# Performance work log

Hardware: AMD Instinct MI355X
Metric: run time of the kernel (lower is better)

Reference implementation:

```python
"""One inference step of a 2-layer interleaved hybrid decoder: HGRN2 (layer 0) / chunked gMLP (layer 1).

Each layer is a single widened mixer sub-layer with DeepNorm post-LayerNorm:
    x <- LayerNorm(ALPHA * x + mixer(x)),  ALPHA = (2*DEPTH)**0.25.
Layer i uses mixer (i mod 2): 0 -> HGRN2 gated linear recurrence with state expansion,
1 -> chunked (128-position) causal spatial-gating MLP.

Inputs:
  x_prompt   (BATCH, SEQ, D_MODEL)           new sequences, positions 0..SEQ-1
  x_sample   (DEC_BATCH, DEC_SEQ, D_MODEL)   new tokens at positions PAST_LEN..PAST_LEN+DEC_SEQ-1
  state_hgrn (N_A_LAYERS, DEC_BATCH, N_HEADS_A, HEAD_K, HEAD_V)  recurrent HGRN2 state after PAST_LEN tokens
  weights (see setup_inputs)
Outputs (tuple):
  y_prompt          (BATCH, SEQ, D_MODEL)
  y_sample          (DEC_BATCH, DEC_SEQ, D_MODEL)
  new_hgrn_prompt   (N_A_LAYERS, BATCH, N_HEADS_A, HEAD_K, HEAD_V)      final HGRN2 state of the prompts
  new_hgrn_sample   (N_A_LAYERS, DEC_BATCH, N_HEADS_A, HEAD_K, HEAD_V)  updated HGRN2 state of the samples
  new_chunk_v_sample(N_B_LAYERS, DEC_BATCH, DEC_SEQ, E_B)             normalised v rows opening a new 128-chunk
"""
import jax, jax.numpy as jnp
from jax import lax

D_MODEL = 1024
BATCH = 8
SEQ = 2048
DEPTH = 2
DEC_BATCH = 128
DEC_SEQ = 4

EXPAND = 2
E_A = EXPAND * D_MODEL
HEAD_K = 128
N_HEADS_A = E_A // HEAD_K
HEAD_V = E_A // N_HEADS_A
CHUNK_A = 64
E_B = EXPAND * D_MODEL
CHUNK_B = 128
GROUP_B = 128
N_GROUPS_B = E_B // GROUP_B
N_A_LAYERS = (DEPTH + 1) // 2
N_B_LAYERS = DEPTH // 2
ALPHA = (2 * DEPTH) ** 0.25
BETA = (8 * DEPTH) ** -0.25
LN_EPS = 1e-5


def layer_norm(x, g, b):
    xf = x.astype(jnp.float32)
    mu = jnp.mean(xf, axis=-1, keepdims=True)
    var = jnp.mean(jnp.square(xf - mu), axis=-1, keepdims=True)
    y = (xf - mu) * lax.rsqrt(var + LN_EPS) * g.astype(jnp.float32) + b.astype(jnp.float32)
    return y.astype(x.dtype)


def hgrn2_recurrence(q, log_f, v, s0):
    """S_t = diag(f_t) S_{t-1} + (1 - f_t) v_t^T ; o_t = S_t^T q_t, evaluated chunkwise (exact per token).
    q, log_f: (B, L, H, K); v: (B, L, H, V); s0: (B, H, K, V). Returns o (B, L, H, V), S_L (B, H, K, V)."""
    bsz, seq_len, n_heads, _ = q.shape
    pad = (-seq_len) % CHUNK_A
    n_chunks = (seq_len + pad) // CHUNK_A

    def to_chunks(t):
        t = jnp.pad(t.astype(jnp.float32), ((0, 0), (0, pad), (0, 0), (0, 0)))
        return t.reshape(bsz, n_chunks, CHUNK_A, n_heads, t.shape[-1]).transpose(1, 0, 3, 2, 4)

    qc, lfc, vc = to_chunks(q), to_chunks(log_f), to_chunks(v)
    causal = jnp.tril(jnp.ones((CHUNK_A, CHUNK_A), dtype=bool))

    def step(s, inp):
        qn, lfn, vn = inp
        kn = -jnp.expm1(lfn)
        cum = jnp.cumsum(lfn, axis=2)
        cum_last = cum[:, :, -1:, :]
        q_dec = qn * jnp.exp(cum)
        k_inv = kn * jnp.exp(-cum)
        scores = jnp.where(causal, jnp.einsum('bhtk,bhsk->bhts', q_dec, k_inv), 0.0)
        o = jnp.einsum('bhts,bhsv->bhtv', scores, vn) + jnp.einsum('bhtk,bhkv->bhtv', q_dec, s)
        k_end = kn * jnp.exp(cum_last - cum)
        s_new = jnp.exp(cum_last[:, :, 0, :])[..., None] * s + jnp.einsum('bhsk,bhsv->bhkv', k_end, vn)
        return s_new, o

    s_final, o = lax.scan(step, s0.astype(jnp.float32), (qc, lfc, vc))
    o = o.transpose(1, 0, 3, 2, 4).reshape(bsz, n_chunks * CHUNK_A, n_heads, -1)[:, :seq_len]
    return o, s_final


def hgrn2_branch(x, s0, w_in, lb, gnorm, w_out):
    """x: (B, L, D); s0: (B, H, K, V); lb: (H*K,) forget lower bound. Returns (B, L, D), new state."""
    bsz, seq_len, _ = x.shape
    proj = x @ w_in
    q, f_logit, i_in, gate = jnp.split(proj, 4, axis=-1)
    q = jax.nn.silu(q).reshape(bsz, seq_len, N_HEADS_A, HEAD_K)
    log_f = jnp.logaddexp(jnp.log(lb), jnp.log1p(-lb) + jax.nn.log_sigmoid(f_logit.astype(jnp.float32)))
    log_f = log_f.reshape(bsz, seq_len, N_HEADS_A, HEAD_K)
    v = i_in.reshape(bsz, seq_len, N_HEADS_A, HEAD_V)
    o, s_new = hgrn2_recurrence(q, log_f, v, s0)
    o = o * lax.rsqrt(jnp.mean(jnp.square(o), axis=-1, keepdims=True) + LN_EPS)
    o = o * gnorm.astype(jnp.float32).reshape(N_HEADS_A, HEAD_V)
    o = o.reshape(bsz, seq_len, E_A).astype(x.dtype) * jax.nn.silu(gate)
    return o @ w_out, s_new.astype(s0.dtype)


def chunk_gmlp_branch(x, w_in, lnv_g, lnv_b, w_s, b_s, w_out):
    """Chunked causal spatial gating: u * (tril(W_s) v + b) * silu(z); chunks of CHUNK_B start at positions
    that are multiples of 128. x: (B, L, D). Returns (B, L, D) and the normalised v rows (B, L, E_B)."""
    bsz, seq_len, _ = x.shape
    proj = x @ w_in
    u, v = jnp.split(jax.nn.gelu(proj[..., :2 * E_B]), 2, axis=-1)
    z = proj[..., 2 * E_B:]
    v = layer_norm(v, lnv_g, lnv_b)
    pad = (-seq_len) % CHUNK_B
    n_chunks = (seq_len + pad) // CHUNK_B
    vc = jnp.pad(v, ((0, 0), (0, pad), (0, 0))).reshape(bsz, n_chunks, CHUNK_B, N_GROUPS_B, GROUP_B)
    w_causal = jnp.where(jnp.tril(jnp.ones((CHUNK_B, CHUNK_B), dtype=bool)), w_s, 0.0)
    mixed = jnp.einsum('gts,bnsgc->bntgc', w_causal, vc) + b_s.T[None, None, :, :, None]
    mixed = mixed.reshape(bsz, n_chunks * CHUNK_B, E_B)[:, :seq_len]
    out = u * mixed * jax.nn.silu(z)
    return out @ w_out, v


def setup_inputs(seed: int = 0) -> dict:
    key = jax.random.key(seed)
    ks = jax.random.split(key, 16)
    nrm = jax.random.normal
    f32 = jnp.float32
    return {
        "x_prompt": nrm(ks[0], (BATCH, SEQ, D_MODEL), f32),
        "x_sample": nrm(ks[1], (DEC_BATCH, DEC_SEQ, D_MODEL), f32),
        "state_hgrn": 0.5 * nrm(ks[2], (N_A_LAYERS, DEC_BATCH, N_HEADS_A, HEAD_K, HEAD_V), f32),
        "w_in_a": nrm(ks[3], (N_A_LAYERS, D_MODEL, 4 * E_A), f32) * D_MODEL ** -0.5,
        "lb_logits_a": 0.1 * nrm(ks[4], (N_A_LAYERS + 1, N_HEADS_A * HEAD_K), f32),
        "gnorm_a": 1.0 + 0.02 * nrm(ks[5], (N_A_LAYERS, E_A), f32),
        "w_out_a": nrm(ks[6], (N_A_LAYERS, E_A, D_MODEL), f32) * (E_A ** -0.5 * BETA),
        "w_in_b": nrm(ks[7], (N_B_LAYERS, D_MODEL, 3 * E_B), f32) * D_MODEL ** -0.5,
        "lnv_g_b": 1.0 + 0.02 * nrm(ks[8], (N_B_LAYERS, E_B), f32),
        "lnv_b_b": 0.02 * nrm(ks[9], (N_B_LAYERS, E_B), f32),
        "w_s_b": nrm(ks[10], (N_B_LAYERS, N_GROUPS_B, CHUNK_B, CHUNK_B), f32) * CHUNK_B ** -0.5,
        "b_s_b": 1.0 + 0.02 * nrm(ks[11], (N_B_LAYERS, N_GROUPS_B, CHUNK_B), f32),
        "w_out_b": nrm(ks[12], (N_B_LAYERS, E_B, D_MODEL), f32) * (E_B ** -0.5 * BETA),
        "ln_g": 1.0 + 0.02 * nrm(ks[13], (DEPTH, D_MODEL), f32),
        "ln_b": 0.02 * nrm(ks[14], (DEPTH, D_MODEL), f32),
    }


def reference(x_prompt, x_sample, state_hgrn, w_in_a, lb_logits_a, gnorm_a, w_out_a, w_in_b, lnv_g_b,
              lnv_b_b, w_s_b, b_s_b, w_out_b, ln_g, ln_b):
    lb_all = jnp.cumsum(jax.nn.softmax(lb_logits_a.astype(jnp.float32), axis=0), axis=0)
    hp, hs = x_prompt, x_sample
    hgrn_prompt, hgrn_sample, chunk_v_sample = [], [], []
    for layer in range(DEPTH):
        j = layer // 2
        if layer % 2 == 0:
            s_zero = jnp.zeros((hp.shape[0], N_HEADS_A, HEAD_K, HEAD_V), state_hgrn.dtype)
            dp, sp = hgrn2_branch(hp, s_zero, w_in_a[j], lb_all[j], gnorm_a[j], w_out_a[j])
            ds, ss = hgrn2_branch(hs, state_hgrn[j], w_in_a[j], lb_all[j], gnorm_a[j], w_out_a[j])
            hgrn_prompt.append(sp)
            hgrn_sample.append(ss)
        else:
            dp, _ = chunk_gmlp_branch(hp, w_in_b[j], lnv_g_b[j], lnv_b_b[j], w_s_b[j], b_s_b[j], w_out_b[j])
            ds, vs = chunk_gmlp_branch(hs, w_in_b[j], lnv_g_b[j], lnv_b_b[j], w_s_b[j], b_s_b[j], w_out_b[j])
            chunk_v_sample.append(vs)
        hp = layer_norm(ALPHA * hp + dp, ln_g[layer], ln_b[layer])
        hs = layer_norm(ALPHA * hs + ds, ln_g[layer], ln_b[layer])
    return (hp, hs, jnp.stack(hgrn_prompt), jnp.stack(hgrn_sample), jnp.stack(chunk_v_sample))
```

## Files before the change

kernel.hip:

```cpp
#include <hip/hip_runtime.h>
#include <hip/hip_cooperative_groups.h>
#include <cstdio>
#include <cstdint>
namespace cg = cooperative_groups;
#define MK_MULTI 0
namespace pg8 {
#define PG8_LAS __attribute__((address_space(3)))
typedef unsigned short bf16_t;
typedef short bf16x8 __attribute__((ext_vector_type(8)));
typedef float f32x4 __attribute__((ext_vector_type(4)));
typedef unsigned u32x4 __attribute__((ext_vector_type(4)));
constexpr int BM = 256, BK = 64, HALF = 128, HTB = HALF * BK * 2  , STAGE_BYTES = 8 * HTB, NXCD = 8, WGM = 8;

__host__ __device__ __forceinline__ int lds_byte(int r, int c) { const int st = (r >> 4) * 2 + (c >> 5), rr = r & 15, cc = c & 31, ob = rr * 64 + cc * 2; return st * 1024 + (ob ^ (((ob >> 9) & 1) << 5)); }
__host__ __device__ __forceinline__ void stage_rc(int b, int& R, int& C) { const int st = b / 1024, sb = b % 1024, swz = sb ^ (((sb >> 9) & 1) << 5); R = (st >> 1) * 16 + swz / 64; C = (st & 1) * 32 + (swz % 64) / 2; }
__host__ __device__ __forceinline__ int perm32(int rho) { const int n = rho >> 4, i = rho & 15; return 8 * (i >> 2) + 4 * n + (i & 3); }

struct Unit { int pm, pn; };
struct Gemm { const bf16_t* A; const bf16_t* Bt; int M, N, K; int nt = 0; };

struct StaticOrder {
    int nM, nN, nwg, G, c;
    __host__ __device__ void init(int M, int N, int G_, int c_) { nM = M / BM; nN = N / BM; nwg = nM * nN; G = G_; c = c_; }
    __host__ __device__ bool next(int i, Unit& u) const {
// ... 355 lines not shown
        }
    }
    __syncthreads();
}

struct Ptrs {
    const float *xp, *xs, *state, *w_in_a, *lb_logits, *gnorm, *w_out_a, *w_in_b, *lnv_g, *lnv_b, *w_s, *b_s, *w_out_b, *ln_g, *ln_b;
    float* out; unsigned char* ws;
};

__device__ __forceinline__ void p0_prologue(const Ptrs& P, LAS unsigned char* lds) {
    const int tid = threadIdx.x, lane = tid & 63, wave = __builtin_amdgcn_readfirstlane(tid >> 6);
    LAS float* scr = (LAS float*)(lds + wave * 16384);
    const int gw = blockIdx.x * 8 + wave, NGW = gridDim.x * 8;
    constexpr int I_A = (DM / 64) * (4 * EA / 32), I_OA = (EA / 64) * (DM / 32), I_B = (DM / 64) * (3 * EA / 32), I_OB = I_OA, NITEMS = I_A + I_OA + I_B + I_OB;
    const int n_early = (gridDim.x >= 128) ? I_A : NITEMS;
    for (int it = gw; it < n_early; it += NGW) {
        int r = it;
        if (r < I_A) { p0_transpose_item(P.w_in_a, DM, 4 * EA, (bf16*)(P.ws + WS_WINA), scr, r, lane); continue; } r -= I_A;
        if (r < I_OA) { p0_transpose_item(P.w_out_a, EA, DM, (bf16*)(P.ws + WS_WOUTA), scr, r, lane); continue; } r -= I_OA;
        if (r < I_B) { p0_transpose_item(P.w_in_b, DM, 3 * EA, (bf16*)(P.ws + WS_WINB), scr, r, lane, true); continue; } r -= I_B;
        p0_transpose_item(P.w_out_b, EA, DM, (bf16*)(P.ws + WS_WOUTB), scr, r, lane);
    }
    const size_t gtid = (size_t)blockIdx.x * 512 + tid, GT = (size_t)gridDim.x * 512;
    {
        const f32x4* xp4 = (const f32x4*)P.xp; const f32x4* xs4 = (const f32x4*)P.xs; v2u* xb = (v2u*)(P.ws + WS_XB);
        constexpr size_t NP4 = (size_t)MP * DM / 4, NT4 = (size_t)MT * DM / 4;
        for (size_t q = gtid; q < NT4; q += 4 * GT) { f32x4 v[4];
#pragma unroll
            for (int k = 0; k < 4; ++k) { size_t qq = q + k * GT; qq = qq < NT4 ? qq : NT4 - 1; v[k] = __builtin_nontemporal_load(qq < NP4 ? xp4 + qq : xs4 + (qq - NP4)); }
#pragma unroll
            for (int k = 0; k < 4; ++k) { const size_t qq = q + k * GT; if (qq < NT4) { v2u o; o.x = pkbf(v[k].x, v[k].y); o.y = pkbf(v[k].z, v[k].w); xb[qq] = o; } } }
    }
    {
        const f32x4* w4 = (const f32x4*)P.w_s; v2u* wb = (v2u*)(P.ws + WS_WSB);
        for (size_t q = gtid; q < (size_t)16 * 128 * 128 / 4; q += GT) { const int e = (int)(q * 4), s = e & 127, t = (e >> 7) & 127; const f32x4 v = w4[q];
            v2u o; o.x = pkbf(s <= t ? v.x : 0.f, s + 1 <= t ? v.y : 0.f); o.y = pkbf(s + 2 <= t ? v.z : 0.f, s + 3 <= t ? v.w : 0.f); wb[q] = o; }
    }
    if (gtid < 2048) { float* lb = (float*)(P.ws + WS_LB); lb[gtid] = 1.0f / (1.0f + expf(P.lb_logits[2048 + gtid] - P.lb_logits[gtid])); }
    if (gtid < 4) { ((unsigned*)(P.ws + WS_CTL))[64 * gtid] = 0u; }
}

__device__ __forceinline__ void p0_late_weights(const Ptrs& P, LAS unsigned char* lds, int widx, int nw) {
    const int tid = threadIdx.x, lane = tid & 63, wave = __builtin_amdgcn_readfirstlane(tid >> 6);
    LAS float* scr = (LAS float*)(lds + wave * 16384);
    constexpr int I_OA = (EA / 64) * (DM / 32), I_B = (DM / 64) * (3 * EA / 32), I_OB = I_OA, NLATE = I_OA + I_B + I_OB;
    for (int it = widx * 8 + wave; it < NLATE; it += nw * 8) {
        int r = it;
        if (r < I_OA) { p0_transpose_item(P.w_out_a, EA, DM, (bf16*)(P.ws + WS_WOUTA), scr, r, lane); continue; } r -= I_OA;
        if (r < I_B) { p0_transpose_item(P.w_in_b, DM, 3 * EA, (bf16*)(P.ws + WS_WINB), scr, r, lane, true); continue; } r -= I_B;
        p0_transpose_item(P.w_out_b, EA, DM, (bf16*)(P.ws + WS_WOUTB), scr, r, lane);
    }
}

struct OneUnit {
    pg8::Unit u0;
    __device__ __forceinline__ bool next(int i, pg8::Unit& u) const { if (i != 0) return false; u = u0; return true; }
    __device__ __forceinline__ void a_ready(const pg8::Unit&) const {}
    __device__ __forceinline__ void done(const pg8::Unit&) const {}
};
template <bool FINAL, int NR, bool PARTS = false>
__device__ __forceinline__ void ln_rows(const Ptrs& P, const f32x4* g4, const f32x4* b4, int mbase, int mstride, int mend, int lane) {
    const bf16* D = (const bf16*)(P.ws + WS_D); bf16* H1B = (bf16*)(P.ws + WS_XB);
    f32x4 v[NR][4]; float s[NR];
#pragma unroll
    for (int k = 0; k < NR; ++k) { int m = mbase + k * mstride; m = m < mend ? m : mend - 1;
        f32x4 x[4];
        if (FINAL) { const v2u* h4 = (const v2u*)(H1B + (size_t)m * DM);
#pragma unroll
            for (int j = 0; j < 4; ++j) { const v2u r = __builtin_nontemporal_load(h4 + 64 * j + lane); x[j].x = bf_lo(r.x); x[j].y = bf_hi(r.x); x[j].z = bf_lo(r.y); x[j].w = bf_hi(r.y); } }
        else { const f32x4* x4 = (const f32x4*)(m < MP ? P.xp + (size_t)m * DM : P.xs + (size_t)(m - MP) * DM);
#pragma unroll
            for (int j = 0; j < 4; ++j) x[j] = __builtin_nontemporal_load(x4 + 64 * j + lane); }
        if (PARTS) { const f32x4* d4 = (const f32x4*)(P.ws + WS_DP) + (size_t)(m - MP) * (DM / 4);
#pragma unroll
            for (int j = 0; j < 4; ++j) v[k][j] = x[j] * ALPHA + ((d4[64 * j + lane] + d4[64 * j + lane + 512 * DM / 4]) + (d4[64 * j + lane + 2 * 512 * DM / 4] + d4[64 * j + lane + 3 * 512 * DM / 4])); }
        else { const v2u* d4 = (const v2u*)(D + (size_t)m * DM);
#pragma unroll
            for (int j = 0; j < 4; ++j) { const v2u r = __builtin_nontemporal_load(d4 + 64 * j + lane); f32x4 d; d.x = bf_lo(r.x); d.y = bf_hi(r.x); d.z = bf_lo(r.y); d.w = bf_hi(r.y); v[k][j] = x[j] * ALPHA + d; } } }
#pragma unroll
    for (int k = 0; k < NR; ++k) { s[k] = 0.f;
#pragma unroll
        for (int j = 0; j < 4; ++j) s[k] += (v[k][j].x + v[k][j].y) + (v[k][j].z + v[k][j].w); }
#pragma unroll
    for (int o = 1; o < 64; o <<= 1) {
#pragma unroll
        for (int k = 0; k < NR; ++k) s[k] += __shfl_xor(s[k], o); }
#pragma unroll
    for (int k = 0; k < NR; ++k) { const float mean = s[k] * (1.0f / DM); s[k] = 0.f;
#pragma unroll
        for (int j = 0; j < 4; ++j) { v[k][j] = v[k][j] - mean; s[k] += (v[k][j].x * v[k][j].x + v[k][j].y * v[k][j].y) + (v[k][j].z * v[k][j].z + v[k][j].w * v[k][j].w); } }
#pragma unroll
    for (int o = 1; o < 64; o <<= 1) {
#pragma unroll
        for (int k = 0; k < NR; ++k) s[k] += __shfl_xor(s[k], o); }
#pragma unroll
    for (int j = 0; j < 4; ++j) { const f32x4 gg = g4[64 * j + lane], bb = b4[64 * j + lane];
#pragma unroll
        for (int k = 0; k < NR; ++k) { const int m = mbase + k * mstride; if (m < mend) { const float rstd = __builtin_amdgcn_rsqf(s[k] * (1.0f / DM) + LN_EPS); const f32x4 y = v[k][j] * rstd * gg + bb;
            if (FINAL) { __builtin_nontemporal_store(y, (f32x4*)(P.out + OUT_Y + (size_t)m * DM) + 64 * j + lane); }
            else { v2u o; o.x = pkbf(y.x, y.y); o.y = pkbf(y.z, y.w); ((v2u*)(H1B + (size_t)m * DM))[64 * j + lane] = o; } } } }
}
template <bool FINAL>
__device__ __forceinline__ void ln_phase(const Ptrs& P, LAS unsigned char* lds, int layer) {
    const int tid = threadIdx.x, lane = tid & 63, wave = tid >> 6;
    const int G = (int)gridDim.x, bx = (int)blockIdx.x;
    const f32x4* g4 = (const f32x4*)(P.ln_g + layer * DM); const f32x4* b4 = (const f32x4*)(P.ln_b + layer * DM);
    if (G <= 32) {
        for (int m = bx * 8 + wave; m < MT; m += G * 8) ln_rows<FINAL, 1>(P, g4, b4, m, 0, MT, lane);
        return;
    }
    if (bx < 32) {
        unsigned* cnt = (unsigned*)(P.ws + WS_CTL) + 64 * (2 + layer);
        const int unit = bx >> 2, ks = bx & 3;
        pg8::Gemm g{(const bf16*)(P.ws + WS_O) + ks * 512, (const bf16*)(P.ws + (FINAL ? WS_WOUTB : WS_WOUTA)) + ks * 512, MT, DM, EA, 8};
        OneUnit S; S.u0.pm = MP / 256 + (unit >> 2); S.u0.pn = unit & 3;
        pg8::EpiF32 E{(float*)(P.ws + WS_DP) + (size_t)ks * 512 * DM - (size_t)MP * DM, DM};
        pg8::gemm_phase<pg8::EpiF32, OneUnit, true, true>(lds, g, S, E);
        asm volatile("s_waitcnt vmcnt(0)" ::: "memory");
        __syncthreads();
        if (tid == 0) {
            __builtin_amdgcn_fence(__ATOMIC_RELEASE, "agent"); asm volatile("s_waitcnt vmcnt(0)" ::: "memory");
            __hip_atomic_fetch_add(cnt, 1u, __ATOMIC_RELAXED, __HIP_MEMORY_SCOPE_AGENT);
            while (__hip_atomic_load(cnt, __ATOMIC_RELAXED, __HIP_MEMORY_SCOPE_AGENT) < 32u) __builtin_amdgcn_s_sleep(4);
            __builtin_amdgcn_fence(__ATOMIC_ACQUIRE, "agent"); asm volatile("s_waitcnt vmcnt(0)" ::: "memory");
        }
        __syncthreads();
        __builtin_amdgcn_fence(__ATOMIC_ACQUIRE, "agent");
        ln_rows<FINAL, 2, true>(P, g4, b4, MP + bx * 16 + wave * 2, 1, MT, lane);
    } else {
        const int nw = (G - 32) * 8;
        for (int m = (bx - 32) * 8 + wave; m < MP; m += 3 * nw) ln_rows<FINAL, 3>(P, g4, b4, m, nw, MP, lane);
    }
}

#define MFMA16(a, b, c) __builtin_amdgcn_mfma_f32_16x16x32_bf16((a), (b), (c), 0, 0, 0)
__device__ __forceinline__ void hgrn_unit(LAS unsigned char* lds, const bf16* Q, const bf16* LF, const bf16* V, const bf16* G, bf16* O, const float* gnorm,
                                          int m0, int h, float* s_out, int nb, int ne, bool store_state) {
    const int tid = threadIdx.x, lane = tid & 63, wid = __builtin_amdgcn_readfirstlane(tid >> 6);
    const int i = lane & 15, g = lane >> 4, wq = wid & 3, hc = h * 128;
    constexpr int SQ = 136, SK = 72, nch = 32;
    LAS unsigned char* QD = lds; LAS unsigned char* KI = lds + 17408; LAS unsigned char* KET = lds + 34816; LAS unsigned char* VT = lds + 53248; LAS unsigned char* ST = lds + 71680;
    LAS float* DEC = (LAS float*)(lds + 106496); LAS float* GN = (LAS float*)(lds + 111104);
    if (tid < 128) GN[tid] = gnorm[hc + tid];
    if (wid < 4) {
        const int t0 = 16 * wid;
        v2u gq_n[8], gq_c[8], po[8];
        const bf16* gp = G + ((size_t)h * MT + (size_t)(m0 + t0 + i)) * 128 + 4 * g;
        bf16* orow = O + (size_t)(m0 + t0 + i) * 2048 + hc + 4 * g;
        bf16* prow = orow;
#define LOAD_GATE(nn) do { const int nc_ = (nn) < nch ? (nn) : nch - 1; const bf16* gb_ = gp + (size_t)nc_ * 8192; \
        _Pragma("unroll") for (int vt = 0; vt < 8; ++vt) gq_n[vt] = __builtin_nontemporal_load((const v2u*)(gb_ + 16 * vt)); } while (0)
#define STORE_PREV() do { _Pragma("unroll") for (int vt = 0; vt < 8; ++vt) *(v2u*)(prow + 16 * vt) = po[vt]; } while (0)
        LOAD_GATE(nb);
        for (int n = 0; n < ne; ++n) {
            if (n < nb) { __syncthreads(); __syncthreads(); continue; }
            int i_ = i, g_ = g; asm volatile("" : "+v"(i_), "+v"(g_));
#pragma unroll
            for (int vt = 0; vt < 8; ++vt) gq_c[vt] = gq_n[vt];
            if (n > nb) STORE_PREV();
            LOAD_GATE(n + 1);
            __syncthreads();
            {
                bf16x8 bq[4];
#pragma unroll
                for (int kk = 0; kk < 4; ++kk) bq[kk] = *(const LAS bf16x8*)(QD + ((t0 + i_) * SQ + 32 * kk + 8 * g_) * 2);
                bf16x8 pc[2];
                {
                    f32x4 sT[4];
#pragma unroll
                    for (int st = 0; st < 4; ++st) {
                        f32x4 a4 = (f32x4){0.f, 0.f, 0.f, 0.f};
#pragma unroll
                        for (int kk = 0; kk < 4; ++kk) { const bf16x8 a = *(const LAS bf16x8*)(KI + ((16 * st + i_) * SQ + 32 * kk + 8 * g_) * 2); a4 = MFMA16(a, bq[kk], a4); }
#pragma unroll
                        for (int r = 0; r < 4; ++r) if (16 * st + 4 * g_ + r > t0 + i_) a4[r] = 0.f;
                        sT[st] = a4;
                    }
#pragma unroll
                    for (int c = 0; c < 2; ++c) { v4u w; w.x = pkbf(sT[2 * c][0], sT[2 * c][1]); w.y = pkbf(sT[2 * c][2], sT[2 * c][3]); w.z = pkbf(sT[2 * c + 1][0], sT[2 * c + 1][1]); w.w = pkbf(sT[2 * c + 1][2], sT[2 * c + 1][3]);
                        pc[c] = __builtin_bit_cast(bf16x8, w); }
                }
                f32x4 oa[8]; float ss = 0.f;
#pragma unroll
                for (int vt = 0; vt < 8; ++vt) {
                    f32x4 acc = (f32x4){0.f, 0.f, 0.f, 0.f};
#pragma unroll
                    for (int c = 0; c < 2; ++c) {
                        const v2u lo = *(const LAS v2u*)(VT + ((16 * vt + i_) * SK + 32 * c + 4 * g_) * 2), hi = *(const LAS v2u*)(VT + ((16 * vt + i_) * SK + 32 * c + 16 + 4 * g_) * 2);
                        v4u w; w.x = lo.x; w.y = lo.y; w.z = hi.x; w.w = hi.y; acc = MFMA16(__builtin_bit_cast(bf16x8, w), pc[c], acc); }
#pragma unroll
                    for (int kk = 0; kk < 4; ++kk) { const bf16x8 a = *(const LAS bf16x8*)(ST + ((16 * vt + i_) * SQ + 32 * kk + 8 * g_) * 2); acc = MFMA16(a, bq[kk], acc); }
                    oa[vt] = acc; ss += (acc[0] * acc[0] + acc[1] * acc[1]) + (acc[2] * acc[2] + acc[3] * acc[3]);
                }
                ss += __shfl_xor(ss, 16); ss += __shfl_xor(ss, 32);
                const float sc = __builtin_amdgcn_rsqf(ss * (1.0f / 128.0f) + LN_EPS);
#pragma unroll
                for (int vt = 0; vt < 8; ++vt) { const v2u gg = gq_c[vt]; const f32x4 gn = *(const LAS f32x4*)(GN + 16 * vt + 4 * g_) * sc;
                    po[vt].x = pkbf(oa[vt][0] * gn[0] * bf_lo(gg.x), oa[vt][1] * gn[1] * bf_hi(gg.x)); po[vt].y = pkbf(oa[vt][2] * gn[2] * bf_lo(gg.y), oa[vt][3] * gn[3] * bf_hi(gg.y)); }
                prow = orow + (size_t)n * (64 * 2048);
            }
            __syncthreads();
        }
        STORE_PREV();
#undef STORE_PREV
#undef LOAD_GATE
    } else {
        const int cp = i, rg = g, c0 = 32 * wq + 2 * cp;
        const size_t pofs = ((size_t)h * MT + (size_t)(m0 + 16 * rg)) * 128 + c0;
        const bf16* qp = Q + pofs; const bf16* lp = LF + pofs; const bf16* vp = V + pofs;
        unsigned rq[16], rl[16], rv[16];
        unsigned sq[16], sk[16], ske0[8], ske1[8]; float det0, det1;
#define LOAD_RAW(nn) do { const int nc_ = (nn) < nch ? (nn) : nch - 1; const bf16* qb_ = qp + (size_t)nc_ * 8192; const bf16* lb_ = lp + (size_t)nc_ * 8192; const bf16* vb_ = vp + (size_t)nc_ * 8192; \
        _Pragma("unroll") for (int r = 0; r < 16; ++r) { rl[r] = *(const unsigned*)(lb_ + r * 128); rq[r] = *(const unsigned*)(qb_ + r * 128); } (void)vb_; } while (0)
#define LOAD_V(nn) do { const int nc_ = (nn) < nch ? (nn) : nch - 1; const bf16* vb_ = vp + (size_t)nc_ * 8192; _Pragma("unroll") for (int r = 0; r < 16; ++r) rv[r] = *(const unsigned*)(vb_ + r * 128); } while (0)
#define PREP_REGS() do { \
        float su0 = 0.f, su1 = 0.f; \
        _Pragma("unroll") for (int r = 0; r < 16; ++r) { const f16x2 hh = __builtin_bit_cast(f16x2, rl[r]); su0 += (float)hh.x; su1 += (float)hh.y; } \
        float off0 = 0.f, off1 = 0.f, tot0 = 0.f, tot1 = 0.f; \
        _Pragma("unroll") for (int j = 0; j < 4; ++j) { const float a_ = __shfl(su0, cpx + 16 * j), b_ = __shfl(su1, cpx + 16 * j); if (j < rgx) { off0 += a_; off1 += b_; } tot0 += a_; tot1 += b_; } \
        const float et0 = __expf(tot0), et1 = __expf(tot1); float p0 = __expf(off0), p1 = __expf(off1); det0 = et0; det1 = et1; \
        float kp0 = 0.f, kp1 = 0.f; \
        _Pragma("unroll") for (int r = 0; r < 16; ++r) { const f16x2 hh = __builtin_bit_cast(f16x2, rl[r]); const float f0 = __expf((float)hh.x), f1 = __expf((float)hh.y); \
            p0 *= f0; p1 *= f1; \
            const float ki0 = (1.0f - f0) * __builtin_amdgcn_rcpf(p0), ki1 = (1.0f - f1) * __builtin_amdgcn_rcpf(p1); const float ke0 = ki0 * et0, ke1 = ki1 * et1; \
            sq[r] = pkbf(bf_lo(rq[r]) * p0, bf_hi(rq[r]) * p1); sk[r] = pkbf(ki0, ki1); \
            if (r & 1) { ske0[r >> 1] = pkbf(kp0, ke0); ske1[r >> 1] = pkbf(kp1, ke1); } \
            kp0 = ke0; kp1 = ke1; } } while (0)
#define DUMP_REGS() do { \
        _Pragma("unroll") for (int r = 0; r < 16; ++r) { *(LAS unsigned*)(QD + ((16 * rgx + r) * SQ + c0x) * 2) = sq[r]; *(LAS unsigned*)(KI + ((16 * rgx + r) * SQ + c0x) * 2) = sk[r]; } \
        { v4u w_; w_.x = ske0[0]; w_.y = ske0[1]; w_.z = ske0[2]; w_.w = ske0[3]; *(LAS v4u*)(KET + (c0x * SK + 16 * rgx) * 2) = w_; w_.x = ske0[4]; w_.y = ske0[5]; w_.z = ske0[6]; w_.w = ske0[7]; *(LAS v4u*)(KET + (c0x * SK + 16 * rgx + 8) * 2) = w_; \
          w_.x = ske1[0]; w_.y = ske1[1]; w_.z = ske1[2]; w_.w = ske1[3]; *(LAS v4u*)(KET + ((c0x + 1) * SK + 16 * rgx) * 2) = w_; w_.x = ske1[4]; w_.y = ske1[5]; w_.z = ske1[6]; w_.w = ske1[7]; *(LAS v4u*)(KET + ((c0x + 1) * SK + 16 * rgx + 8) * 2) = w_; \
          _Pragma("unroll") for (int hh_ = 0; hh_ < 2; ++hh_) { \
            w_.x = (rv[8 * hh_ + 0] & 0xffffu) | (rv[8 * hh_ + 1] << 16); w_.y = (rv[8 * hh_ + 2] & 0xffffu) | (rv[8 * hh_ + 3] << 16); w_.z = (rv[8 * hh_ + 4] & 0xffffu) | (rv[8 * hh_ + 5] << 16); w_.w = (rv[8 * hh_ + 6] & 0xffffu) | (rv[8 * hh_ + 7] << 16); \
            *(LAS v4u*)(VT + (c0x * SK + 16 * rgx + 8 * hh_) * 2) = w_; \
            w_.x = (rv[8 * hh_ + 0] >> 16) | (rv[8 * hh_ + 1] & 0xffff0000u); w_.y = (rv[8 * hh_ + 2] >> 16) | (rv[8 * hh_ + 3] & 0xffff0000u); w_.z = (rv[8 * hh_ + 4] >> 16) | (rv[8 * hh_ + 5] & 0xffff0000u); w_.w = (rv[8 * hh_ + 6] >> 16) | (rv[8 * hh_ + 7] & 0xffff0000u); \
            *(LAS v4u*)(VT + ((c0x + 1) * SK + 16 * rgx + 8 * hh_) * 2) = w_; } } \
        if (rgx == 0) { f32x2 p_; p_.x = det0; p_.y = det1; *(LAS f32x2*)(DEC + c0x) = p_; } } while (0)
        f32x4 S[8][2];
#define WRITE_ST() do { _Pragma("unroll") for (int kt = 0; kt < 8; ++kt) _Pragma("unroll") for (int j = 0; j < 2; ++j) { v2u w_; w_.x = pkbf(S[kt][j][0], S[kt][j][1]); w_.y = pkbf(S[kt][j][2], S[kt][j][3]); \
        *(LAS v2u*)(ST + ((16 * (2 * wq + j) + i) * SQ + 16 * kt + 4 * g) * 2) = w_; } } while (0)
#pragma unroll
        for (int kt = 0; kt < 8; ++kt)
#pragma unroll
            for (int j = 0; j < 2; ++j) S[kt][j] = (f32x4){0.f, 0.f, 0.f, 0.f};
        LOAD_RAW(0); LOAD_V(0);
        WRITE_ST();
        { const int cpx = cp, rgx = rg, c0x = c0; PREP_REGS(); (void)c0x; }
        LOAD_RAW(1);
        for (int n = 0; n < ne; ++n) {
            int i_ = i, g_ = g; asm volatile("" : "+v"(i_), "+v"(g_));
            const int cpx = i_, rgx = g_, c0x = 32 * wq + 2 * i_;
            DUMP_REGS();
            asm volatile("" ::: "memory");
            LOAD_V(n + 1);
            __syncthreads();
            {
                bf16x8 bv[2][2];
#pragma unroll
                for (int j = 0; j < 2; ++j)
#pragma unroll
                    for (int c = 0; c < 2; ++c) bv[j][c] = *(const LAS bf16x8*)(VT + ((16 * (2 * wq + j) + i_) * SK + 32 * c + 8 * g_) * 2);
#pragma unroll
                for (int kt = 0; kt < 8; ++kt) {
                    const f32x4 d = *(const LAS f32x4*)(DEC + 16 * kt + 4 * g_);
                    const bf16x8 a0 = *(const LAS bf16x8*)(KET + ((16 * kt + i_) * SK + 8 * g_) * 2), a1 = *(const LAS bf16x8*)(KET + ((16 * kt + i_) * SK + 32 + 8 * g_) * 2);
#pragma unroll
                    for (int j = 0; j < 2; ++j) { f32x4 acc = S[kt][j] * d; acc = MFMA16(a0, bv[j][0], acc); acc = MFMA16(a1, bv[j][1], acc); S[kt][j] = acc; }
                }
            }
            PREP_REGS();
            LOAD_RAW(n + 2);
            __syncthreads();
            WRITE_ST();
        }
        if (store_state) {
            float* op = s_out + (4 * g) * 128 + 32 * wq + i;
#pragma unroll
            for (int kt = 0; kt < 8; ++kt) {
#pragma unroll
                for (int j = 0; j < 2; ++j)
#pragma unroll
                    for (int r = 0; r < 4; ++r) __builtin_nontemporal_store(S[kt][j][r], op + r * 128 + 16 * j);
                op += 2048; asm volatile("" : "+v"(op));
            }
        }
#undef WRITE_ST
#undef DUMP_REGS
#undef PREP_REGS
#undef LOAD_RAW
#undef LOAD_V
    }
}

__device__ __forceinline__ void hgrn_sample_units(LAS unsigned char* lds, const bf16* Q, const bf16* LF, const bf16* V, const bf16* G, bf16* O, const float* gnorm,
                                                  const float* state, float* out_hs, int su0, int stride) {
    int tid_ = threadIdx.x; asm volatile("" : "+v"(tid_));
    const int tid = tid_, lane = tid & 63, wid = tid >> 6, kr = tid >> 5, vc = tid & 31;
    LAS float* SQv = (LAS float*)lds; LAS float* SFv = SQv + 512; LAS float* SKv = SQv + 1024; LAS float* SVv = SQv + 1536; LAS float* RED = SQv + 2048;
    if (su0 >= 2048) return;
    f32x4 S[8], Sn[8]; unsigned short nq, nl, nv;
    const int tt = tid >> 7, tk = tid & 127;
#define SU_LOAD(su_) do { const int b_ = (su_) >> 4, h_ = (su_) & 15; const f32x4* sp_ = (const f32x4*)(state + (size_t)(su_) * 16384 + kr * 128 + 4 * vc); \
        _Pragma("unroll") for (int p = 0; p < 8; ++p) Sn[p] = __builtin_nontemporal_load(sp_ + p * 512); \
        const size_t idx_ = ((size_t)h_ * MT + (size_t)(MP + 4 * b_ + tt)) * 128 + tk; nq = Q[idx_]; nl = LF[idx_]; nv = V[idx_]; } while (0)
    SU_LOAD(su0);
    for (int su = su0; su < 2048; su += stride) {
        const int b = su >> 4, h = su & 15;
#pragma unroll
        for (int p = 0; p < 8; ++p) S[p] = Sn[p];
        { const float q = __builtin_bit_cast(float, (unsigned)nq << 16), v = __builtin_bit_cast(float, (unsigned)nv << 16);
          const float f = __expf((float)__builtin_bit_cast(_Float16, nl));
          SQv[tid] = q; SFv[tid] = f; SKv[tid] = 1.0f - f; SVv[tid] = v; }
        { const int sn = (su + stride) < 2048 ? (su + stride) : su; SU_LOAD(sn); }
        __syncthreads();
        f32x4 o[4];
#pragma unroll
        for (int t = 0; t < 4; ++t) {
            const f32x4 vv = *(const LAS f32x4*)(SVv + t * 128 + 4 * vc); f32x4 acc = (f32x4){0.f, 0.f, 0.f, 0.f};
#pragma unroll
            for (int p = 0; p < 8; ++p) { const int k = t * 128 + kr + 16 * p; const float f = SFv[k], kn = SKv[k], q = SQv[k]; S[p] = S[p] * f + vv * kn; acc += S[p] * q; }
            o[t] = acc;
        }
        { f32x4* op = (f32x4*)(out_hs + (size_t)su * 16384 + kr * 128 + 4 * vc);
#pragma unroll
          for (int p = 0; p < 8; ++p) __builtin_nontemporal_store(S[p], op + p * 512); }
#pragma unroll
        for (int t = 0; t < 4; ++t) { o[t].x += __shfl_xor(o[t].x, 32); o[t].y += __shfl_xor(o[t].y, 32); o[t].z += __shfl_xor(o[t].z, 32); o[t].w += __shfl_xor(o[t].w, 32); }
        if (lane < 32) {
#pragma unroll
            for (int t = 0; t < 4; ++t) *(LAS f32x4*)(RED + (wid * 4 + t) * 128 + 4 * vc) = o[t];
        }
        __syncthreads();
        if (wid < 4) {
            const int t = wid; float a0 = 0.f, a1 = 0.f;
#pragma unroll
            for (int w2 = 0; w2 < 8; ++w2) { a0 += RED[(w2 * 4 + t) * 128 + lane]; a1 += RED[(w2 * 4 + t) * 128 + lane + 64]; }
            const float ss = wave_sum(a0 * a0 + a1 * a1); const float sc = __builtin_amdgcn_rsqf(ss * (1.0f / 128.0f) + LN_EPS);
            const int row = MP + 4 * b + t; const size_t gi = ((size_t)h * MT + (size_t)row) * 128;
            const float g0 = __builtin_bit_cast(float, (unsigned)G[gi + lane] << 16), g1 = __builtin_bit_cast(float, (unsigned)G[gi + lane + 64] << 16);
            bf16* orow = O + (size_t)row * 2048 + h * 128;
            orow[lane] = (bf16)(pkbf(a0 * sc * gnorm[h * 128 + lane] * g0, 0.f) & 0xffffu); orow[lane + 64] = (bf16)(pkbf(a1 * sc * gnorm[h * 128 + lane + 64] * g1, 0.f) & 0xffffu);
        }
        __syncthreads();
    }
#undef SU_LOAD
}

__device__ __forceinline__ void hgrn_phase(const Ptrs& P, LAS unsigned char* lds, int ctr_idx) {
    const bf16* Q = (const bf16*)(P.ws + WS_Q); const bf16* LF = (const bf16*)(P.ws + WS_LF); const bf16* V = (const bf16*)(P.ws + WS_V); const bf16* G = (const bf16*)(P.ws + WS_G);
    bf16* O = (bf16*)(P.ws + WS_O);
    const int Gd = (int)gridDim.x, bx = (int)blockIdx.x;
    if (Gd >= 256) {
        constexpr int SPLIT = 16;
        if (bx < 256) { const int pu = bx & 127; const bool late = bx >= 128;
            hgrn_unit(lds, Q, LF, V, G, O, P.gnorm, (pu >> 4) * 2048, pu & 15, P.out + OUT_HP + (size_t)pu * 16384, late ? SPLIT : 0, late ? 32 : SPLIT, late); }
        if (bx < 128) hgrn_sample_units(lds, Q, LF, V, G, O, P.gnorm, P.state, P.out + OUT_HS, bx, 128);
    } else {
        const bool split = Gd > 128;
        if (!split || bx < 128) {
            for (int pu = bx; pu < 128; pu += (split ? 128 : Gd)) hgrn_unit(lds, Q, LF, V, G, O, P.gnorm, (pu >> 4) * 2048, pu & 15, P.out + OUT_HP + (size_t)pu * 16384, 0, 32, true);
        }
        if (!split || bx >= 128) { const int sid = split ? bx - 128 : bx, ns = split ? Gd - 128 : Gd; __syncthreads(); hgrn_sample_units(lds, Q, LF, V, G, O, P.gnorm, P.state, P.out + OUT_HS, sid, ns); }
    }
    (void)ctr_idx;
}

__device__ __forceinline__ void gate_phase(const Ptrs& P, LAS unsigned char* lds) {
    const int tid = threadIdx.x, lane = tid & 63, wid = __builtin_amdgcn_readfirstlane(tid >> 6);
    const int i = lane & 15, g = lane >> 4;
    constexpr int SW = 136;
    const bf16* U = (const bf16*)(P.ws + WS_U); const bf16* Vb = (const bf16*)(P.ws + WS_VB); bf16* GT = (bf16*)(P.ws + WS_O);
    const float* part = (const float*)(P.ws + WS_PART); const bf16* WSB = (const bf16*)(P.ws + WS_WSB);
    LAS unsigned char* WT = lds; LAS unsigned char* VNT = lds + 34816; LAS f32x2* STT = (LAS f32x2*)(lds + 69632);
    int cur_grp = -1;
    for (int u = blockIdx.x; u < 2048; u += gridDim.x) {
        const int grp = u & 15, m0 = (u >> 4) * 128;
        v2u uq[8]; float bq_[8];
        { const size_t og0 = ((size_t)grp * MT + (size_t)(m0 + i)) * 128 + 16 * wid + 4 * g;
#pragma unroll
          for (int tt = 0; tt < 8; ++tt) { uq[tt] = __builtin_nontemporal_load((const v2u*)(U + og0 + (size_t)tt * 16 * 128)); bq_[tt] = P.b_s[grp * 128 + 16 * tt + i]; } }
        __syncthreads();
        if (grp != cur_grp) {
#pragma unroll
            for (int it = 0; it < 4; ++it) { const int idx = tid + 512 * it, row = idx >> 4, c16 = idx & 15;
                *(LAS v4u*)(WT + (row * SW) * 2 + c16 * 16) = *(const v4u*)(WSB + (size_t)grp * 16384 + row * 128 + c16 * 8); }
            cur_grp = grp;
        }
        unsigned vraw[16];
#pragma unroll
        for (int r = 0; r < 16; ++r) vraw[r] = __builtin_nontemporal_load((const unsigned*)(Vb + ((size_t)grp * MT + (size_t)(m0 + 16 * wid + r)) * 128 + 2 * lane));
        if (tid < 128) { const f32x2* pr = (const f32x2*)(part + (size_t)(m0 + tid) * 64); float s = 0.f, ss = 0.f;
#pragma unroll
            for (int j = 0; j < 32; ++j) { const f32x2 p = pr[j]; s += p.x; ss += p.y; }
            const float mean = s * (1.0f / 2048.0f), var = ss * (1.0f / 2048.0f) - mean * mean; f32x2 o; o.x = mean; o.y = 1.0f / sqrtf(var + LN_EPS); STT[tid] = o; }
        __syncthreads();
        {
            const int c0 = grp * 128 + 2 * lane; const float g0 = P.lnv_g[c0], g1 = P.lnv_g[c0 + 1], b0 = P.lnv_b[c0], b1 = P.lnv_b[c0 + 1];
            float y0[16], y1[16];
#pragma unroll
            for (int r = 0; r < 16; ++r) { const int row = 16 * wid + r; const unsigned raw = vraw[r]; const f32x2 st = STT[row];
                y0[r] = (bf_lo(raw) - st.x) * st.y * g0 + b0; y1[r] = (bf_hi(raw) - st.x) * st.y * g1 + b1; }
#pragma unroll
            for (int hh = 0; hh < 2; ++hh) { v4u w0, w1;
                w0.x = pkbf(y0[8 * hh + 0], y0[8 * hh + 1]); w0.y = pkbf(y0[8 * hh + 2], y0[8 * hh + 3]); w0.z = pkbf(y0[8 * hh + 4], y0[8 * hh + 5]); w0.w = pkbf(y0[8 * hh + 6], y0[8 * hh + 7]);
                w1.x = pkbf(y1[8 * hh + 0], y1[8 * hh + 1]); w1.y = pkbf(y1[8 * hh + 2], y1[8 * hh + 3]); w1.z = pkbf(y1[8 * hh + 4], y1[8 * hh + 5]); w1.w = pkbf(y1[8 * hh + 6], y1[8 * hh + 7]);
                *(LAS v4u*)(VNT + ((2 * lane) * SW + 16 * wid + 8 * hh) * 2) = w0; *(LAS v4u*)(VNT + ((2 * lane + 1) * SW + 16 * wid + 8 * hh) * 2) = w1; }
        }
        __syncthreads();
        {
            bf16x8 av[4];
#pragma unroll
            for (int kk = 0; kk < 4; ++kk) av[kk] = *(const LAS bf16x8*)(VNT + ((16 * wid + i) * SW + 32 * kk + 8 * g) * 2);
#pragma unroll
            for (int tt = 0; tt < 8; ++tt) {
                f32x4 acc = (f32x4){0.f, 0.f, 0.f, 0.f};
#pragma unroll
                for (int kk = 0; kk < 4; ++kk) if (kk <= (tt >> 1)) { const bf16x8 b = *(const LAS bf16x8*)(WT + ((16 * tt + i) * SW + 32 * kk + 8 * g) * 2); acc = MFMA16(av[kk], b, acc); }
                const int t = 16 * tt + i; const float bias = bq_[tt];
                const size_t off = (size_t)(m0 + t) * 2048 + grp * 128 + 16 * wid + 4 * g;
                const v2u uu = uq[tt];
                v2u w; w.x = pkbf(bf_lo(uu.x) * (acc[0] + bias), bf_hi(uu.x) * (acc[1] + bias));
                w.y = pkbf(bf_lo(uu.y) * (acc[2] + bias), bf_hi(uu.y) * (acc[3] + bias));
                *(v2u*)(GT + off) = w;
            }
        }
    }
    for (int sb = (int)gridDim.x - 1 - (int)blockIdx.x; sb < 128; sb += gridDim.x) {
        __syncthreads();
        const int mrow = MP + 4 * sb;
        if (tid < 4) { const f32x2* pr = (const f32x2*)(part + (size_t)(mrow + tid) * 64); float s = 0.f, ss = 0.f;
            for (int j = 0; j < 32; ++j) { const f32x2 p = pr[j]; s += p.x; ss += p.y; }
            const float mean = s * (1.0f / 2048.0f), var = ss * (1.0f / 2048.0f) - mean * mean; f32x2 o; o.x = mean; o.y = 1.0f / sqrtf(var + LN_EPS); STT[tid] = o; }
        __syncthreads();
        const int c = 4 * tid, grp = c >> 7;
        const f32x4 lg = *(const f32x4*)(P.lnv_g + c), lb = *(const f32x4*)(P.lnv_b + c);
        f32x4 vn[4];
#pragma unroll
        for (int t = 0; t < 4; ++t) { const v2u raw = *(const v2u*)(Vb + ((size_t)grp * MT + (size_t)(mrow + t)) * 128 + (c & 127)); const f32x2 st = STT[t];
            f32x4 x; x.x = bf_lo(raw.x); x.y = bf_hi(raw.x); x.z = bf_lo(raw.y); x.w = bf_hi(raw.y);
            vn[t] = (x - st.x) * st.y * lg + lb;
            __builtin_nontemporal_store(vn[t], (f32x4*)(P.out + OUT_CV + (size_t)(4 * sb + t) * 2048 + c)); }
#pragma unroll
        for (int t = 0; t < 4; ++t) { const float bias = P.b_s[grp * 128 + t]; f32x4 mx = (f32x4){bias, bias, bias, bias};
#pragma unroll
            for (int s = 0; s < 4; ++s) if (s <= t) mx += vn[s] * P.w_s[(size_t)grp * 16384 + t * 128 + s];
            const size_t off = (size_t)(mrow + t) * 2048 + c; const size_t offg = ((size_t)grp * MT + (size_t)(mrow + t)) * 128 + (c & 127); const v2u uu = *(const v2u*)(U + offg);
            v2u w; w.x = pkbf(bf_lo(uu.x) * mx.x, bf_hi(uu.x) * mx.y); w.y = pkbf(bf_lo(uu.y) * mx.z, bf_hi(uu.y) * mx.w);
            *(v2u*)(GT + off) = w; }
    }
}

struct Args { const float* in[15]; float* out; unsigned char* ws; int ph_lo, ph_hi; };
__global__ void __launch_bounds__(512, 2) mk_fwd(Args a) {
    extern __shared__ __attribute__((aligned(16))) unsigned char lds_raw[];
    LAS unsigned char* lds = (LAS unsigned char*)lds_raw;
    Ptrs P;
    P.xp = a.in[0]; P.xs = a.in[1]; P.state = a.in[2]; P.w_in_a = a.in[3]; P.lb_logits = a.in[4]; P.gnorm = a.in[5]; P.w_out_a = a.in[6]; P.w_in_b = a.in[7];
    P.lnv_g = a.in[8]; P.lnv_b = a.in[9]; P.w_s = a.in[10]; P.b_s = a.in[11]; P.w_out_b = a.in[12]; P.ln_g = a.in[13]; P.ln_b = a.in[14]; P.out = a.out; P.ws = a.ws;
    const int lo = a.ph_lo, hi = a.ph_hi;
    volatile LAS unsigned* bst = (volatile LAS unsigned*)(lds + 131072 + 64);
    if (threadIdx.x == 0) { bst[0] = 0u; bst[1] = 0u; }
    __syncthreads();
    XcdBarrier bar = xcd_barrier_post((unsigned*)(P.ws + WS_BAR), bst);
    if (lo < 0) cg::this_grid().sync();
#define IN(k) (lo <= (k) && (k) < hi)
#define SEAM(k) do { if (IN(k) && IN((k) + 1)) { xcd_barrier(bar); } } while (0)
#ifndef PROBE_REP
#define PROBE_REP -1
#endif
#define REP(k) for (int rep_ = 0; rep_ < ((PROBE_REP == (k)) ? 2 : 1); ++rep_, (void)((PROBE_REP == (k) && rep_ == 1) ? (cg::this_grid().sync(), 0) : 0))
    const int G = (int)gridDim.x, c = (int)blockIdx.x;
    if (IN(0)) REP(0) { p0_prologue(P, lds); }
    SEAM(0);
    if (IN(1)) REP(1) {
        pg8::Gemm g{(const bf16*)(P.ws + WS_XB), (const bf16*)(P.ws + WS_WINA), MT, 4 * EA, DM}; pg8::StaticOrder S; S.init(MT, 4 * EA, G, c);
        pg8::EpiHgrnIn E{(bf16*)(P.ws + WS_Q), (const float*)(P.ws + WS_LB)};
        pg8::gemm_phase<pg8::EpiHgrnIn, pg8::StaticOrder, true, true>(lds, g, S, E);
        if (G >= 128) {
            const int nfull = S.nwg / G, nlast = S.nwg - nfull * G;
            __syncthreads();
            if (nlast == 0 || nlast >= G) p0_late_weights(P, lds, c, G);
            else if (c >= nlast) p0_late_weights(P, lds, c - nlast, G - nlast);
        }
    }
    SEAM(1);
    if (IN(2)) REP(2) { hgrn_phase(P, lds, rep_); }
    SEAM(2);
    if (IN(3)) REP(3) {
        const int Mo = G > 32 ? MP : MT;
        pg8::Gemm g{(const bf16*)(P.ws + WS_O), (const bf16*)(P.ws + WS_WOUTA), Mo, DM, EA}; pg8::StaticOrder S; S.init(Mo, DM, G, c);
        pg8::EpiBf16Plain E{(bf16*)(P.ws + WS_D), DM};
        pg8::gemm_phase<pg8::EpiBf16Plain, pg8::StaticOrder, true, true>(lds, g, S, E);
    }
    SEAM(3);
    if (IN(4)) REP(4) { ln_phase<false>(P, lds, 0); }
    SEAM(4);
    if (IN(5)) REP(5) {
        pg8::Gemm g{(const bf16*)(P.ws + WS_XB), (const bf16*)(P.ws + WS_WINB), MT, 3 * EA, DM}; pg8::StaticOrder S; S.init(MT, 3 * EA, G, c);
        pg8::EpiGmlpIn E{(bf16*)(P.ws + WS_U), (float*)(P.ws + WS_PART)};
        pg8::gemm_phase<pg8::EpiGmlpIn, pg8::StaticOrder, true, true>(lds, g, S, E);
    }
    SEAM(5);
    if (IN(6)) REP(6) { gate_phase(P, lds); }
    SEAM(6);
    if (IN(7)) REP(7) {
        const int Mo = G > 32 ? MP : MT;
// ... 36 lines not shown
```

Before: 928.7 us.

## Add lightweight warm-up path for late HGRN2 split units skipping unused chunk work

For the late half of each split HGRN2 prompt unit, the preceding chunks only need to rebuild the recurrent state, not outputs. The new warm-up loop has the output waves stage log-forget and v rows into LDS through a three-slot register ring. The state waves skip the q and k-inverse packing and write-out and perform only the state update. The split point moves from 16 to 15 to fit the ring size. This rebalances work between the early and late units and adds register pressure and extra LDS staging.

New measurement: 926.9 us. Within noise of the previous version (-0.2%).

```diff
diff --git a/kernel.hip b/kernel.hip
--- a/kernel.hip
+++ b/kernel.hip
@@ -531,9 +531,25 @@
 #define LOAD_GATE(nn) do { const int nc_ = (nn) < nch ? (nn) : nch - 1; const bf16* gb_ = gp + (size_t)nc_ * 8192; \
         _Pragma("unroll") for (int vt = 0; vt < 8; ++vt) gq_n[vt] = __builtin_nontemporal_load((const v2u*)(gb_ + 16 * vt)); } while (0)
 #define STORE_PREV() do { _Pragma("unroll") for (int vt = 0; vt < 8; ++vt) *(v2u*)(prow + 16 * vt) = po[vt]; } while (0)
+        if (nb > 0) {
+            const size_t so_ = ((size_t)h * MT + (size_t)(m0 + 16 * wid + (lane >> 4))) * 128 + 8 * (lane & 15);
+            const bf16* sl_ = LF + so_; const bf16* sv_ = V + so_;
+            LAS unsigned char* RLs = lds + ((16 * wid + (lane >> 4)) * 128 + 8 * (lane & 15)) * 2; LAS unsigned char* RVs = RLs + 16384;
+            v4u r0[8], r1[8], r2[8];
+#define WU_LOAD(R, cc) do { const int nc_ = (cc) < nch ? (cc) : nch - 1; const size_t co_ = (size_t)nc_ * 8192; \
+            _Pragma("unroll") for (int j = 0; j < 4; ++j) { R[j] = *(const v4u*)(sl_ + co_ + (size_t)j * 4 * 128); R[4 + j] = *(const v4u*)(sv_ + co_ + (size_t)j * 4 * 128); } } while (0)
+#define WU_STAGE(R) do { _Pragma("unroll") for (int j = 0; j < 4; ++j) { *(LAS v4u*)(RLs + j * 4 * 256) = R[j]; *(LAS v4u*)(RVs + j * 4 * 256) = R[4 + j]; } } while (0)
+            WU_LOAD(r0, 1); WU_LOAD(r1, 2); WU_LOAD(r2, 3);
+            for (int n = 0; n < nb; n += 3) {
+                WU_STAGE(r0); WU_LOAD(r0, n + 4); __syncthreads(); __syncthreads();
+                WU_STAGE(r1); WU_LOAD(r1, n + 5); __syncthreads(); __syncthreads();
+                WU_STAGE(r2); WU_LOAD(r2, n + 6); __syncthreads(); __syncthreads();
+            }
+#undef WU_LOAD
+#undef WU_STAGE
+        }
         LOAD_GATE(nb);
-        for (int n = 0; n < ne; ++n) {
-            if (n < nb) { __syncthreads(); __syncthreads(); continue; }
+        for (int n = nb; n < ne; ++n) {
             int i_ = i, g_ = g; asm volatile("" : "+v"(i_), "+v"(g_));
 #pragma unroll
             for (int vt = 0; vt < 8; ++vt) gq_c[vt] = gq_n[vt];
@@ -593,7 +609,7 @@
 #define LOAD_RAW(nn) do { const int nc_ = (nn) < nch ? (nn) : nch - 1; const bf16* qb_ = qp + (size_t)nc_ * 8192; const bf16* lb_ = lp + (size_t)nc_ * 8192; const bf16* vb_ = vp + (size_t)nc_ * 8192; \
         _Pragma("unroll") for (int r = 0; r < 16; ++r) { rl[r] = *(const unsigned*)(lb_ + r * 128); rq[r] = *(const unsigned*)(qb_ + r * 128); } (void)vb_; } while (0)
 #define LOAD_V(nn) do { const int nc_ = (nn) < nch ? (nn) : nch - 1; const bf16* vb_ = vp + (size_t)nc_ * 8192; _Pragma("unroll") for (int r = 0; r < 16; ++r) rv[r] = *(const unsigned*)(vb_ + r * 128); } while (0)
-#define PREP_REGS() do { \
+#define PREP_REGS(full_) do { \
         float su0 = 0.f, su1 = 0.f; \
         _Pragma("unroll") for (int r = 0; r < 16; ++r) { const f16x2 hh = __builtin_bit_cast(f16x2, rl[r]); su0 += (float)hh.x; su1 += (float)hh.y; } \
         float off0 = 0.f, off1 = 0.f, tot0 = 0.f, tot1 = 0.f; \
@@ -603,11 +619,11 @@
         _Pragma("unroll") for (int r = 0; r < 16; ++r) { const f16x2 hh = __builtin_bit_cast(f16x2, rl[r]); const float f0 = __expf((float)hh.x), f1 = __expf((float)hh.y); \
             p0 *= f0; p1 *= f1; \
             const float ki0 = (1.0f - f0) * __builtin_amdgcn_rcpf(p0), ki1 = (1.0f - f1) * __builtin_amdgcn_rcpf(p1); const float ke0 = ki0 * et0, ke1 = ki1 * et1; \
-            sq[r] = pkbf(bf_lo(rq[r]) * p0, bf_hi(rq[r]) * p1); sk[r] = pkbf(ki0, ki1); \
+            if (full_) { sq[r] = pkbf(bf_lo(rq[r]) * p0, bf_hi(rq[r]) * p1); sk[r] = pkbf(ki0, ki1); } \
             if (r & 1) { ske0[r >> 1] = pkbf(kp0, ke0); ske1[r >> 1] = pkbf(kp1, ke1); } \
             kp0 = ke0; kp1 = ke1; } } while (0)
-#define DUMP_REGS() do { \
-        _Pragma("unroll") for (int r = 0; r < 16; ++r) { *(LAS unsigned*)(QD + ((16 * rgx + r) * SQ + c0x) * 2) = sq[r]; *(LAS unsigned*)(KI + ((16 * rgx + r) * SQ + c0x) * 2) = sk[r]; } \
+#define DUMP_REGS(full_) do { \
+        if (full_) _Pragma("unroll") for (int r = 0; r < 16; ++r) { *(LAS unsigned*)(QD + ((16 * rgx + r) * SQ + c0x) * 2) = sq[r]; *(LAS unsigned*)(KI + ((16 * rgx + r) * SQ + c0x) * 2) = sk[r]; } \
         { v4u w_; w_.x = ske0[0]; w_.y = ske0[1]; w_.z = ske0[2]; w_.w = ske0[3]; *(LAS v4u*)(KET + (c0x * SK + 16 * rgx) * 2) = w_; w_.x = ske0[4]; w_.y = ske0[5]; w_.z = ske0[6]; w_.w = ske0[7]; *(LAS v4u*)(KET + (c0x * SK + 16 * rgx + 8) * 2) = w_; \
           w_.x = ske1[0]; w_.y = ske1[1]; w_.z = ske1[2]; w_.w = ske1[3]; *(LAS v4u*)(KET + ((c0x + 1) * SK + 16 * rgx) * 2) = w_; w_.x = ske1[4]; w_.y = ske1[5]; w_.z = ske1[6]; w_.w = ske1[7]; *(LAS v4u*)(KET + ((c0x + 1) * SK + 16 * rgx + 8) * 2) = w_; \
           _Pragma("unroll") for (int hh_ = 0; hh_ < 2; ++hh_) { \
@@ -625,12 +641,42 @@
             for (int j = 0; j < 2; ++j) S[kt][j] = (f32x4){0.f, 0.f, 0.f, 0.f};
         LOAD_RAW(0); LOAD_V(0);
         WRITE_ST();
-        { const int cpx = cp, rgx = rg, c0x = c0; PREP_REGS(); (void)c0x; }
-        LOAD_RAW(1);
-        for (int n = 0; n < ne; ++n) {
+        { const int cpx = cp, rgx = rg, c0x = c0; PREP_REGS(nb == 0); (void)c0x; }
+        if (nb > 0) {
+            { const int nc_ = nb < nch ? nb : nch - 1; const bf16* qb_ = qp + (size_t)nc_ * 8192;
+#pragma unroll
+              for (int r = 0; r < 16; ++r) rq[r] = *(const unsigned*)(qb_ + r * 128); }
+            for (int n = 0; n < nb; ++n) {
+                int i_ = i, g_ = g; asm volatile("" : "+v"(i_), "+v"(g_));
+                const int cpx = i_, rgx = g_, c0x = 32 * wq + 2 * i_;
+                DUMP_REGS(false);
+                __syncthreads();
+                {
+                    bf16x8 bv[2][2];
+#pragma unroll
+                    for (int j = 0; j < 2; ++j)
+#pragma unroll
+                        for (int c = 0; c < 2; ++c) bv[j][c] = *(const LAS bf16x8*)(VT + ((16 * (2 * wq + j) + i_) * SK + 32 * c + 8 * g_) * 2);
+#pragma unroll
+                    for (int kt = 0; kt < 8; ++kt) {
+                        const f32x4 d = *(const LAS f32x4*)(DEC + 16 * kt + 4 * g_);
+                        const bf16x8 a0 = *(const LAS bf16x8*)(KET + ((16 * kt + i_) * SK + 8 * g_) * 2), a1 = *(const LAS bf16x8*)(KET + ((16 * kt + i_) * SK + 32 + 8 * g_) * 2);
+#pragma unroll
+                        for (int j = 0; j < 2; ++j) { f32x4 acc = S[kt][j] * d; acc = MFMA16(a0, bv[j][0], acc); acc = MFMA16(a1, bv[j][1], acc); S[kt][j] = acc; }
+                    }
+                }
+#pragma unroll
+                for (int r = 0; r < 16; ++r) { rl[r] = *(const LAS unsigned*)(lds + ((16 * rgx + r) * 128 + c0x) * 2); rv[r] = *(const LAS unsigned*)(lds + 16384 + ((16 * rgx + r) * 128 + c0x) * 2); }
+                PREP_REGS(n + 1 == nb);
+                __syncthreads();
+            }
+            WRITE_ST();
+            LOAD_RAW(nb + 1);
+        } else { LOAD_RAW(1); }
+        for (int n = nb; n < ne; ++n) {
             int i_ = i, g_ = g; asm volatile("" : "+v"(i_), "+v"(g_));
             const int cpx = i_, rgx = g_, c0x = 32 * wq + 2 * i_;
-            DUMP_REGS();
+            DUMP_REGS(true);
             asm volatile("" ::: "memory");
             LOAD_V(n + 1);
             __syncthreads();
@@ -648,7 +694,7 @@
                     for (int j = 0; j < 2; ++j) { f32x4 acc = S[kt][j] * d; acc = MFMA16(a0, bv[j][0], acc); acc = MFMA16(a1, bv[j][1], acc); S[kt][j] = acc; }
                 }
             }
-            PREP_REGS();
+            PREP_REGS(true);
             LOAD_RAW(n + 2);
             __syncthreads();
             WRITE_ST();
@@ -731,7 +777,7 @@
     bf16* O = (bf16*)(P.ws + WS_O);
     const int Gd = (int)gridDim.x, bx = (int)blockIdx.x;
     if (Gd >= 256) {
-        constexpr int SPLIT = 16;
+        constexpr int SPLIT = 15; static_assert(SPLIT % 3 == 0, "the warm-up loader's register ring has three slots");
         if (bx < 256) { const int pu = bx & 127; const bool late = bx >= 128;
             hgrn_unit(lds, Q, LF, V, G, O, P.gnorm, (pu >> 4) * 2048, pu & 15, P.out + OUT_HP + (size_t)pu * 16384, late ? SPLIT : 0, late ? 32 : SPLIT, late); }
         if (bx < 128) hgrn_sample_units(lds, Q, LF, V, G, O, P.gnorm, P.state, P.out + OUT_HS, bx, 128);
```
